# Kernel optimization log

Measured on AMD Instinct MI355X. Metric: run time of the kernel, lower is better.

Reference implementation:

```python
import jax, jax.numpy as jnp
from jax import lax


D_MODEL = 2048
BATCH = 4
SEQ = 4096
DEPTH = 1

N_META = 16
POOL_WINDOWS = (2, 4, 8, 16)
POOL_GROUP = 256
POOL_WIDTH = POOL_GROUP * len(POOL_WINDOWS)
MLA_HEADS = 16
Q_LORA = 512
KV_LORA = 512
QK_NOPE = 128
QK_ROPE = 64
V_DIM = 128
QK_DIM = QK_NOPE + QK_ROPE
MLA_WIDTH = MLA_HEADS * V_DIM
ROPE_THETA = 10000.0
SOFTMAX_SCALE = QK_DIM ** -0.5
D_FF = 5632
Q_BLOCK = 128
EPS = 1e-6
SPLITS = (POOL_WIDTH,
          POOL_WIDTH + Q_LORA,
          POOL_WIDTH + Q_LORA + KV_LORA,
          POOL_WIDTH + Q_LORA + KV_LORA + QK_ROPE,
          POOL_WIDTH + Q_LORA + KV_LORA + QK_ROPE + D_MODEL)
IN_COLS = POOL_WIDTH + Q_LORA + KV_LORA + QK_ROPE + 2 * D_MODEL


def _rmsnorm(x, gain):
    x32 = x.astype(jnp.float32)
    y = x32 * lax.rsqrt(jnp.mean(x32 * x32, axis=-1, keepdims=True) + EPS)
    return (y * gain.astype(jnp.float32)).astype(x.dtype)


def _swiglu(h, w_gu, w_down):
    g, u = jnp.split(h @ w_gu, 2, axis=-1)
    return (jax.nn.silu(g) * u) @ w_down


def _rope_tables(L, dtype):
    pos = jnp.arange(L, dtype=jnp.float32)
    inv = ROPE_THETA ** (-jnp.arange(0, QK_ROPE, 2, dtype=jnp.float32) / QK_ROPE)
    ang = pos[:, None] * inv[None, :]
    ang = jnp.concatenate([ang, ang], axis=-1)
    return jnp.cos(ang).astype(dtype), jnp.sin(ang).astype(dtype)


def _rotate(x, cos, sin):
    x1, x2 = jnp.split(x, 2, axis=-1)
    return x * cos + jnp.concatenate([-x2, x1], axis=-1) * sin


def _multiscale_pool(u, pool_w, pool_scale):
    B, L, _ = u.shape
    u32 = u.astype(jnp.float32)
    cs = jnp.concatenate([jnp.zeros_like(u32[:, :1]), jnp.cumsum(u32, axis=1)], axis=1)
    hi = jnp.arange(1, L + 1)
    outs = []
    for g, w in enumerate(POOL_WINDOWS):
        csg = cs[..., g * POOL_GROUP:(g + 1) * POOL_GROUP]
        lo = jnp.maximum(hi - w, 0)
        cnt = (hi - lo).astype(jnp.float32)[None, :, None]
        mean = (csg[:, hi] - csg[:, lo]) / cnt
        outs.append(mean - u32[..., g * POOL_GROUP:(g + 1) * POOL_GROUP])
    d = jnp.stack(outs, axis=2).astype(u.dtype)
    y = jnp.einsum('blgc,gcd->blgd', d, pool_w).reshape(B, L, POOL_WIDTH)
    return y * pool_scale


def _attend_block(q_blk, q_pos, k, v, k_pos):
    s = jnp.einsum('bqhd,bkhd->bhqk', q_blk, k, preferred_element_type=jnp.float32) * SOFTMAX_SCALE
    mask = k_pos[None, :] <= q_pos[:, None]
    s = jnp.where(mask[None, None], s, jnp.float32(-1e30))
    p = jax.nn.softmax(s, axis=-1).astype(v.dtype)
    return jnp.einsum('bhqk,bkhd->bqhd', p, v)


def _mla(c_q, c_kv, k_rope, q_a_norm, w_q_b, kv_a_norm, w_kv_b, cos, sin):
    B, L, _ = c_q.shape
    q = (_rmsnorm(c_q, q_a_norm) @ w_q_b).reshape(B, L, MLA_HEADS, QK_DIM)
    q_nope, q_pe = jnp.split(q, [QK_NOPE], axis=-1)
    q_pe = _rotate(q_pe, cos[:, None, :], sin[:, None, :])
    kv = (_rmsnorm(c_kv, kv_a_norm) @ w_kv_b).reshape(B, L, MLA_HEADS, QK_NOPE + V_DIM)
    k_nope, v = jnp.split(kv, [QK_NOPE], axis=-1)
    k_pe = _rotate(k_rope, cos, sin)
    q = jnp.concatenate([q_nope, q_pe], axis=-1)
    k = jnp.concatenate([k_nope, jnp.broadcast_to(k_pe[:, :, None, :], (B, L, MLA_HEADS, QK_ROPE))], axis=-1)
    pos = jnp.arange(L)
    o_meta = _attend_block(q[:, :N_META], pos[:N_META], k[:, :N_META], v[:, :N_META], pos[:N_META])
    n_blk = (L - N_META) // Q_BLOCK
    q_real = q[:, N_META:].reshape(B, n_blk, Q_BLOCK, MLA_HEADS, QK_DIM).transpose(1, 0, 2, 3, 4)
    pos_real = pos[N_META:].reshape(n_blk, Q_BLOCK)
    o_real = lax.map(lambda a: _attend_block(a[0], a[1], k, v, pos), (q_real, pos_real))
    o_real = o_real.transpose(1, 0, 2, 3, 4).reshape(B, L - N_META, MLA_HEADS, V_DIM)
    o = jnp.concatenate([o_meta, o_real], axis=1)
    return o.reshape(B, L, MLA_WIDTH)


def _hybrid_mixer(h, w_in, pool_w, pool_scale, w_pool_o, q_a_norm, w_q_b, kv_a_norm, w_kv_b,
                  w_mla_o, w_out, cos, sin):
    z = h @ w_in
    u_pool, c_q, c_kv, k_rope, g_pool, g_mla = jnp.split(z, SPLITS, axis=-1)
    y_pool = _multiscale_pool(u_pool, pool_w, pool_scale) @ w_pool_o
    y_mla = _mla(c_q, c_kv, k_rope, q_a_norm, w_q_b, kv_a_norm, w_kv_b, cos, sin) @ w_mla_o
    y = jax.nn.sigmoid(g_pool) * y_pool + jax.nn.sigmoid(g_mla) * y_mla
    return y @ w_out


def setup_inputs(seed: int = 0) -> dict:
    key = jax.random.key(seed)
    ks = jax.random.split(key, 32)

    def dense(k, shape, fan_in):
        return jax.random.normal(k, shape, jnp.float32) * (fan_in ** -0.5)

    def gain(k, shape):
        return 1.0 + 0.1 * jax.random.normal(k, shape, jnp.float32)

    return {
        'x': jax.random.normal(ks[0], (BATCH, SEQ, D_MODEL), jnp.float32),
        'meta_tokens': jax.random.normal(ks[1], (N_META, D_MODEL), jnp.float32),
        'norm_ffn1_pre': gain(ks[2], (DEPTH, D_MODEL)),
        'norm_ffn1_post': gain(ks[3], (DEPTH, D_MODEL)),
        'ffn1_w_gu': dense(ks[4], (DEPTH, D_MODEL, 2 * D_FF), D_MODEL),
        'ffn1_w_down': dense(ks[5], (DEPTH, D_FF, D_MODEL), D_FF),
        'norm_mix_pre': gain(ks[6], (DEPTH, D_MODEL)),
        'norm_mix_post': gain(ks[7], (DEPTH, D_MODEL)),
        'w_in': dense(ks[8], (DEPTH, D_MODEL, IN_COLS), D_MODEL),
        'pool_w': dense(ks[9], (DEPTH, len(POOL_WINDOWS), POOL_GROUP, POOL_GROUP), POOL_GROUP),
        'pool_scale': gain(ks[10], (DEPTH, POOL_WIDTH)),
        'w_pool_o': dense(ks[11], (DEPTH, POOL_WIDTH, D_MODEL), POOL_WIDTH),
        'q_a_norm': gain(ks[12], (DEPTH, Q_LORA)),
        'w_q_b': dense(ks[13], (DEPTH, Q_LORA, MLA_HEADS * QK_DIM), Q_LORA),
        'kv_a_norm': gain(ks[14], (DEPTH, KV_LORA)),
        'w_kv_b': dense(ks[15], (DEPTH, KV_LORA, MLA_HEADS * (QK_NOPE + V_DIM)), KV_LORA),
        'w_mla_o': dense(ks[16], (DEPTH, MLA_WIDTH, D_MODEL), MLA_WIDTH),
        'w_out': dense(ks[17], (DEPTH, D_MODEL, D_MODEL), D_MODEL),
        'norm_ffn2_pre': gain(ks[18], (DEPTH, D_MODEL)),
        'norm_ffn2_post': gain(ks[19], (DEPTH, D_MODEL)),
        'ffn2_w_gu': dense(ks[20], (DEPTH, D_MODEL, 2 * D_FF), D_MODEL),
        'ffn2_w_down': dense(ks[21], (DEPTH, D_FF, D_MODEL), D_FF),
    }


def reference(x, meta_tokens, norm_ffn1_pre, norm_ffn1_post, ffn1_w_gu, ffn1_w_down,
              norm_mix_pre, norm_mix_post, w_in, pool_w, pool_scale, w_pool_o,
              q_a_norm, w_q_b, kv_a_norm, w_kv_b, w_mla_o, w_out,
              norm_ffn2_pre, norm_ffn2_post, ffn2_w_gu, ffn2_w_down):
    B = x.shape[0]
    meta = jnp.broadcast_to(meta_tokens.astype(x.dtype)[None], (B, N_META, D_MODEL))
    h = jnp.concatenate([meta, x], axis=1)
    L = h.shape[1]
    cos, sin = _rope_tables(L, h.dtype)
    for i in range(DEPTH):
        h = h + 0.5 * _rmsnorm(_swiglu(_rmsnorm(h, norm_ffn1_pre[i]), ffn1_w_gu[i], ffn1_w_down[i]),
                               norm_ffn1_post[i])
        m = _hybrid_mixer(_rmsnorm(h, norm_mix_pre[i]), w_in[i], pool_w[i], pool_scale[i], w_pool_o[i],
                          q_a_norm[i], w_q_b[i], kv_a_norm[i], w_kv_b[i], w_mla_o[i], w_out[i], cos, sin)
        h = h + _rmsnorm(m, norm_mix_post[i])
        h = h + 0.5 * _rmsnorm(_swiglu(_rmsnorm(h, norm_ffn2_pre[i]), ffn2_w_gu[i], ffn2_w_down[i]),
                               norm_ffn2_post[i])
    return h[:, N_META:]
```

## Files before the change

### kernel.hip

```cpp
#include <hip/hip_runtime.h>
#include <hip/hip_cooperative_groups.h>
#include <cstdio>
#include <cstdint>
namespace cg = cooperative_groups;

#ifndef MK_SINGLE
#define MK_SINGLE 1
#endif

#ifndef DUP_ATTN
#define DUP_ATTN 0
#endif
#ifndef DUP_SYNC
#define DUP_SYNC 0
#endif
#ifndef DUP_P1
#define DUP_P1 0
#endif
#ifndef DUP_EW
#define DUP_EW 0
#endif
#define LAS __attribute__((address_space(3)))
typedef unsigned short bf16_t;
typedef short bf16x8 __attribute__((ext_vector_type(8)));
typedef float f32x4 __attribute__((ext_vector_type(4)));
typedef float f32x16 __attribute__((ext_vector_type(16)));
typedef unsigned u32x4 __attribute__((ext_vector_type(4)));
typedef unsigned u32x2 __attribute__((ext_vector_type(2)));
typedef float f32x2 __attribute__((ext_vector_type(2)));
typedef __bf16 bf16x2_t __attribute__((ext_vector_type(2)));

constexpr int M = 16384, DM = 2048, DFF = 5632, NGU = 2 * DFF, SEQ = 4096, NB = 4, NMETA = 16, LP = 4160, NH = 16;
constexpr int QW = 3072;
constexpr float EPS = 1e-6f;
constexpr float QSCALE = 0.10411754627697264f;
constexpr int NPH = 14;

constexpr size_t MiB = 1u << 20;
constexpr size_t WS_COS = 1 * MiB, WS_SIN = 2 * MiB, WS_SSQ = 3 * MiB, WS_RSTD1 = 5 * MiB;
constexpr size_t WS_A1M = 6 * MiB, WS_ACT1M = 6 * MiB + 256 * 1024, WS_D1MP = 6 * MiB + 512 * 1024  , WS_A2M = 7 * MiB + 256 * 1024,
                 WS_ZLOM = 7 * MiB + 512 * 1024, WS_KRM = 7 * MiB + 768 * 1024, WS_CKVNM = 7 * MiB + 832 * 1024;
constexpr size_t WS_KPE = 8 * MiB;
constexpr size_t WS_WIN = 11 * MiB, WS_WKR = 35 * MiB, WS_PWS = 35 * MiB + 512 * 1024, WS_WPO = 36 * MiB, WS_WF = 40 * MiB, WS_WQB = 44 * MiB,
                 WS_WK = 47 * MiB, WS_WV = 49 * MiB, WS_WMO = 51 * MiB, WS_WOUT = 59 * MiB;
constexpr size_t WS_WGU = 67 * MiB, WS_WD = 111 * MiB;
constexpr size_t WS_DPOOL = 67 * MiB, WS_CQN = 99 * MiB, WS_CKVN = 115 * MiB;
constexpr size_t WS_A = 133 * MiB, WS_ACT = 197 * MiB, WS_D1 = 373 * MiB, WS_T = 437 * MiB;
constexpr size_t WS_ZLO = 197 * MiB;
constexpr size_t WS_KN = 133 * MiB, WS_VT = 198 * MiB, WS_Q = 263 * MiB;
constexpr size_t WS_Y = 133 * MiB, WS_MM = 197 * MiB, WS_D2 = 373 * MiB;
constexpr size_t WS_END = 501 * MiB;

constexpr int LDS_BYTES = 147456;

__device__ __forceinline__ unsigned pk2(float lo, float hi) { f32x2 v = {lo, hi}; bf16x2_t b = __builtin_convertvector(v, bf16x2_t); return __builtin_bit_cast(unsigned, b); }
__device__ __forceinline__ float bflo(unsigned u) { return __uint_as_float(u << 16); }
__device__ __forceinline__ float bfhi(unsigned u) { return __uint_as_float(u & 0xffff0000u); }
template <int CTRL> __device__ __forceinline__ float dpp_f(float v) { return __int_as_float(__builtin_amdgcn_update_dpp(0, __float_as_int(v), CTRL, 0xF, 0xF, true)); }
__device__ __forceinline__ float xsum_rows(float v) {
    { auto r = __builtin_amdgcn_permlane16_swap(__float_as_uint(v), __float_as_uint(v), false, false); v = __uint_as_float(r[0]) + __uint_as_float(r[1]); }
    { auto r = __builtin_amdgcn_permlane32_swap(__float_as_uint(v), __float_as_uint(v), false, false); v = __uint_as_float(r[0]) + __uint_as_float(r[1]); }
    return v;
}
__device__ __forceinline__ float wave_sum(float v) {
    v += dpp_f<0xB1>(v);
    v += dpp_f<0x4E>(v);
    v += dpp_f<0x141>(v);
    v += dpp_f<0x140>(v);
    return xsum_rows(v);
}
__device__ __forceinline__ float fsigmoid(float x) { return __builtin_amdgcn_rcpf(1.f + __expf(-x)); }
__device__ __forceinline__ float fsilu(float x) { return x * fsigmoid(x); }
__device__ __forceinline__ u32x4 pack8(const f32x4 a, const f32x4 b) { u32x4 w; w.x = pk2(a[0], a[1]); w.y = pk2(a[2], a[3]); w.z = pk2(b[0], b[1]); w.w = pk2(b[2], b[3]); return w; }
__device__ __forceinline__ void unpack8(const u32x4 w, float (&f)[8]) {
    f[0] = bflo(w.x); f[1] = bfhi(w.x); f[2] = bflo(w.y); f[3] = bfhi(w.y); f[4] = bflo(w.z); f[5] = bfhi(w.z); f[6] = bflo(w.w); f[7] = bfhi(w.w);
}

__device__ __forceinline__ size_t vt_idx(int b, int r, int pos) { return ((((size_t)(b * NH + (r >> 7)) * 65 + (pos >> 6)) * 128 + (r & 127)) << 6) + (pos & 63); }

namespace pg8 {
constexpr int BM = 256, BK = 64, HALF = 128, HTB = HALF * BK * 2, STAGE_BYTES = 8 * HTB, NXCD = 8, WGM = 4;
__host__ __device__ __forceinline__ int lds_byte(int r, int c) { const int st = (r >> 4) * 2 + (c >> 5), rr = r & 15, cc = c & 31, ob = rr * 64 + cc * 2; return st * 1024 + (ob ^ (((ob >> 9) & 1) << 5)); }
__host__ __device__ __forceinline__ void stage_rc(int b, int& R, int& C) { const int st = b / 1024, sb = b % 1024, swz = sb ^ (((sb >> 9) & 1) << 5); R = (st >> 1) * 16 + swz / 64; C = (st & 1) * 32 + (swz % 64) / 2; }
__host__ __device__ __forceinline__ int perm32(int rho) { const int n = rho >> 4, i = rho & 15; return 8 * (i >> 2) + 4 * n + (i & 3); }

struct Unit { int pm, pn; };
struct Gemm { const bf16_t* A; const bf16_t* Bt; int lda, ldb, K, a_pn_off, kshift, kbig, nM, nN; };

struct StaticOrder {
    int nM, nN, nwg, G, c;
    __device__ void init(int nM_, int nN_, int G_, int c_) { nM = nM_; nN = nN_; nwg = nM * nN; G = G_; c = c_; }
    __device__ bool next(int i, Unit& u) const {
        const long L = (long)i * G + c; if (L >= nwg) return false;
        int wgid = (int)L; { const int q = nwg / NXCD, r = nwg % NXCD, xcd = wgid % NXCD, off = wgid / NXCD; wgid = (xcd < r ? xcd * (q + 1) : r * (q + 1) + (xcd - r) * q) + off; }
        const int nig = WGM * nN, gid = wgid / nig, fm = gid * WGM, gsz = (nM - fm) < WGM ? (nM - fm) : WGM;
        u.pm = fm + ((wgid % nig) % gsz); u.pn = (wgid % nig) / gsz; return true;
    }
};

template <class Epi>
__device__ __forceinline__ void gemm_phase(LAS unsigned char* lds, const Gemm g, const int G, const int cidx, const Epi E) {
    const int tid = threadIdx.x, wid = __builtin_amdgcn_readfirstlane(tid >> 6), lane = tid & 63, wr = wid >> 2, wc = wid & 3, fr = lane & 15, fq = lane >> 4;
// ... 92 lines not shown
#define EPI_ROWS const int row0 = u.pm * BM + wr * 64 + fr
#define EPI_FOR_AM _Pragma("unroll") for (int ai = 0; ai < 2; ++ai) _Pragma("unroll") for (int m = 0; m < 4; ++m)
#define EPI_ROWSCALE(arr, ptr) float arr[2][4]; EPI_FOR_AM arr[ai][m] = (ptr)[row0 + ai * HALF + m * 16]

struct EpiPlain {
    bf16_t* O; int ldc;
    __device__ __forceinline__ void operator()(AccRef acc, const Unit& u, int wr, int wc, int fr, int fq) const {
        EPI_ROWS; const int col0 = u.pn * BM + wc * 32 + 8 * fq;
        EPI_FOR_AM { bf16_t* rp = O + (size_t)(row0 + ai * HALF + m * 16) * ldc + col0;
#pragma unroll
            for (int bj = 0; bj < 2; ++bj) *(u32x4*)(rp + bj * HALF) = pack8(acc[ai][bj][m][0], acc[ai][bj][m][1]); }
    }
};
struct EpiSwiGLU {
    bf16_t* O; const float* rstd;
    __device__ __forceinline__ void operator()(AccRef acc, const Unit& u, int wr, int wc, int fr, int fq) const {
        EPI_ROWS; const int col0 = u.pn * HALF + wc * 32 + 8 * fq;
        EPI_ROWSCALE(rsv, rstd);
        EPI_FOR_AM { f32x4 a, b; const float rs = rsv[ai][m];
#pragma unroll
            for (int j = 0; j < 4; ++j) { a[j] = fsilu(acc[ai][0][m][0][j] * rs) * (acc[ai][1][m][0][j] * rs); b[j] = fsilu(acc[ai][0][m][1][j] * rs) * (acc[ai][1][m][1][j] * rs); }
            *(u32x4*)(O + (size_t)(row0 + ai * HALF + m * 16) * DFF + col0) = pack8(a, b); }
    }
};
struct EpiSsq {
    bf16_t* O; float* ssq;
    __device__ __forceinline__ void operator()(AccRef acc, const Unit& u, int wr, int wc, int fr, int fq) const {
        EPI_ROWS; const int col0 = u.pn * BM + wc * 32 + 8 * fq;
        EPI_FOR_AM { const int row = row0 + ai * HALF + m * 16; bf16_t* rp = O + (size_t)row * DM + col0; float s = 0.f;
#pragma unroll
            for (int bj = 0; bj < 2; ++bj) { const f32x4 v0 = acc[ai][bj][m][0], v1 = acc[ai][bj][m][1];
                s += (v0[0] * v0[0] + v0[1] * v0[1]) + (v0[2] * v0[2] + v0[3] * v0[3]) + (v1[0] * v1[0] + v1[1] * v1[1]) + (v1[2] * v1[2] + v1[3] * v1[3]);
                *(u32x4*)(rp + bj * HALF) = pack8(v0, v1); }
            s = xsum_rows(s);
            if (fq == 0) ssq[(size_t)row * 32 + u.pn * 4 + wc] = s; }
    }
};
struct EpiWin {
    bf16_t* Zlo; bf16_t* Cqkv; bf16_t* Zg; float* ssqc; const float* rstd;
    template <int MODE  >
    __device__ __forceinline__ void body(AccRef acc, const Unit& u, int wr, int wc, int fr, int fq, bf16_t* base, const int ldc, const int pnl) const {
        EPI_ROWS; const int col0 = pnl * BM + wc * 32 + 8 * fq;
        EPI_ROWSCALE(rsv, rstd);
        EPI_FOR_AM { const int row = row0 + ai * HALF + m * 16; const float rs = rsv[ai][m]; bf16_t* rp = base + (size_t)row * ldc + col0; float sq = 0.f;
#pragma unroll
            for (int bj = 0; bj < 2; ++bj) { f32x4 v0 = acc[ai][bj][m][0] * rs, v1 = acc[ai][bj][m][1] * rs;
                if (MODE == 2) {
#pragma unroll
                    for (int j = 0; j < 4; ++j) { v0[j] = fsigmoid(v0[j]); v1[j] = fsigmoid(v1[j]); } }
                if (MODE == 1) sq += (v0[0] * v0[0] + v0[1] * v0[1]) + (v0[2] * v0[2] + v0[3] * v0[3]) + (v1[0] * v1[0] + v1[1] * v1[1]) + (v1[2] * v1[2] + v1[3] * v1[3]);
                *(u32x4*)(rp + bj * HALF) = pack8(v0, v1); }
            if (MODE == 1) { sq = xsum_rows(sq); if (fq == 0) ssqc[(size_t)row * 16 + pnl * 4 + wc] = sq; } }
    }
    __device__ __forceinline__ void operator()(AccRef acc, const Unit& u, int wr, int wc, int fr, int fq) const {
        if (u.pn >= 8) body<2>(acc, u, wr, wc, fr, fq, Zg, 4096, u.pn - 8);
        else if (u.pn >= 4) body<1>(acc, u, wr, wc, fr, fq, Cqkv, 1024, u.pn - 4);
        else body<0>(acc, u, wr, wc, fr, fq, Zlo, 2048, u.pn);
    }
};
struct EpiQ {
    bf16_t* Q; const float* cs; const float* sn; const float* rq;
    __device__ __forceinline__ void operator()(AccRef acc, const Unit& u, int wr, int wc, int fr, int fq) const {
        EPI_ROWS;
        EPI_ROWSCALE(rqv, rq);
        if (u.pn < 8) {
            EPI_FOR_AM { const float qs = QSCALE * rqv[ai][m]; bf16_t* rp = Q + (size_t)(row0 + ai * HALF + m * 16) * QW + wc * 32 + 8 * fq;
#pragma unroll
                for (int bj = 0; bj < 2; ++bj) *(u32x4*)(rp + (2 * u.pn + bj) * 192) = pack8(acc[ai][bj][m][0] * qs, acc[ai][bj][m][1] * qs); }
        } else {
            const int head = 4 * (u.pn - 8) + wc;
#pragma unroll
            for (int am = 0; am < 4; ++am) { const int ai = am >> 1;
                f32x4 cv[2][2], sv[2][2];
#pragma unroll
                for (int mm = 0; mm < 2; ++mm) { const int pos = NMETA + ((row0 + ai * HALF + (2 * (am & 1) + mm) * 16) & (SEQ - 1));
                    cv[mm][0] = *(const f32x4*)(cs + pos * 32 + 8 * fq); cv[mm][1] = *(const f32x4*)(cs + pos * 32 + 8 * fq + 4);
                    sv[mm][0] = *(const f32x4*)(sn + pos * 32 + 8 * fq); sv[mm][1] = *(const f32x4*)(sn + pos * 32 + 8 * fq + 4); }
#pragma unroll
                for (int mm = 0; mm < 2; ++mm) { const int m = 2 * (am & 1) + mm; const int row = row0 + ai * HALF + m * 16; const float qs = QSCALE * rqv[ai][m];
                const f32x4 c0 = cv[mm][0], c1 = cv[mm][1], s0 = sv[mm][0], s1 = sv[mm][1];
                const f32x4 x10 = acc[ai][0][m][0], x11 = acc[ai][0][m][1], x20 = acc[ai][1][m][0], x21 = acc[ai][1][m][1];
                const f32x4 o10 = (x10 * c0 - x20 * s0) * qs, o11 = (x11 * c1 - x21 * s1) * qs;
                const f32x4 o20 = (x20 * c0 + x10 * s0) * qs, o21 = (x21 * c1 + x11 * s1) * qs;
                bf16_t* rp = Q + (size_t)row * QW + head * 192 + 128 + 8 * fq;
                *(u32x4*)(rp) = pack8(o10, o11); *(u32x4*)(rp + 32) = pack8(o20, o21); } }
// ... 40 lines not shown
                for (int bj = 0; bj < 2; ++bj) { float gf[8]; unpack8(gv[m][bj], gf);
                    f32x4 v0 = acc[ai][bj][m][0], v1 = acc[ai][bj][m][1];
#pragma unroll
                    for (int j = 0; j < 4; ++j) { v0[j] *= gf[j]; v1[j] *= gf[4 + j]; }
                    *(u32x4*)(T + (size_t)row * DM + col0 + bj * HALF) = pack8(v0, v1); } } }
    }
};
struct EpiGate2 {
    bf16_t* Y; const bf16_t* T; const bf16_t* Zg;
    __device__ __forceinline__ void operator()(AccRef acc, const Unit& u, int wr, int wc, int fr, int fq) const {
        EPI_ROWS; const int col0 = u.pn * BM + wc * 32 + 8 * fq;
#pragma unroll
        for (int ai = 0; ai < 2; ++ai) {
            u32x4 gv[4][2], tv[4][2];
#pragma unroll
            for (int m = 0; m < 4; ++m)
#pragma unroll
                for (int bj = 0; bj < 2; ++bj) { const int row = row0 + ai * HALF + m * 16;
                    gv[m][bj] = *(const u32x4*)(Zg + (size_t)row * 4096 + 2048 + col0 + bj * HALF); tv[m][bj] = *(const u32x4*)(T + (size_t)row * DM + col0 + bj * HALF); }
#pragma unroll
            for (int m = 0; m < 4; ++m) { const int row = row0 + ai * HALF + m * 16;
#pragma unroll
                for (int bj = 0; bj < 2; ++bj) { float gf[8]; unpack8(gv[m][bj], gf); float tf[8]; unpack8(tv[m][bj], tf);
                    f32x4 v0 = acc[ai][bj][m][0], v1 = acc[ai][bj][m][1];
#pragma unroll
                    for (int j = 0; j < 4; ++j) { v0[j] = tf[j] + v0[j] * gf[j]; v1[j] = tf[4 + j] + v1[j] * gf[4 + j]; }
                    *(u32x4*)(Y + (size_t)row * DM + col0 + bj * HALF) = pack8(v0, v1); } } }
    }
};
}

template <int RB, int CB>
__device__ __forceinline__ void skinny(const bf16_t* A, int lda, const bf16_t* W, int ldw, int cbrows, int K, f32x4 (&acc)[RB][CB], int lane) {
    const int fr = lane & 15, fq = lane >> 4;
    const bf16_t* ap = A + (size_t)fr * lda + fq * 32;
    const bf16_t* wp = W + (size_t)fr * ldw + fq * 32;
#pragma unroll
    for (int rb = 0; rb < RB; ++rb)
#pragma unroll
        for (int cb = 0; cb < CB; ++cb) acc[rb][cb] = (f32x4){0.f, 0.f, 0.f, 0.f};
#pragma clang loop unroll_count((RB * CB == 1) ? 4 : 2)
    for (int k0 = 0; k0 < K; k0 += 128) {
        bf16x8 av[RB][4], wv[CB][4];
#pragma unroll
        for (int rb = 0; rb < RB; ++rb)
#pragma unroll
            for (int e = 0; e < 4; ++e) av[rb][e] = *(const bf16x8*)(ap + (size_t)rb * 16 * lda + k0 + e * 8);
#pragma unroll
        for (int cb = 0; cb < CB; ++cb)
#pragma unroll
            for (int e = 0; e < 4; ++e) wv[cb][e] = *(const bf16x8*)(wp + (size_t)cb * cbrows * ldw + k0 + e * 8);
#pragma unroll
        for (int e = 0; e < 4; ++e)
#pragma unroll
            for (int rb = 0; rb < RB; ++rb)
#pragma unroll
                for (int cb = 0; cb < CB; ++cb) acc[rb][cb] = __builtin_amdgcn_mfma_f32_16x16x32_bf16(wv[cb][e], av[rb][e], acc[rb][cb], 0, 0, 0);
    }
}

__device__ __forceinline__ void transpose_item(const float* W, int ldw, int K, bf16_t* WT, int drow0, int scol0, int k0, LAS float* scr, int lane, const float* kg) {
    float tv[32];
    const float* wsrc = W + (size_t)(k0 + (lane >> 5)) * ldw + scol0 + (lane & 31);
#pragma unroll
    for (int i = 0; i < 32; ++i) tv[i] = wsrc[(size_t)(2 * i) * ldw];
    if (kg) {
#pragma unroll
        for (int i = 0; i < 32; ++i) tv[i] *= kg[k0 + 2 * i + (lane >> 5)]; }
#pragma unroll
    for (int i = 0; i < 32; ++i) scr[(2 * i + (lane >> 5)) * 33 + (lane & 31)] = tv[i];
    asm volatile("s_waitcnt lgkmcnt(0)" ::: "memory");
    const int c = lane & 7;
#pragma unroll
    for (int j = 0; j < 4; ++j) { const int n = (lane >> 3) + 8 * j; const LAS float* s = scr + (8 * c) * 33 + n;
        u32x4 o; o.x = pk2(s[0 * 33], s[1 * 33]); o.y = pk2(s[2 * 33], s[3 * 33]); o.z = pk2(s[4 * 33], s[5 * 33]); o.w = pk2(s[6 * 33], s[7 * 33]);
        *(u32x4*)(WT + (size_t)(drow0 + n) * K + k0 + 8 * c) = o; }
    asm volatile("s_waitcnt lgkmcnt(0)" ::: "memory");
}
__device__ __forceinline__ int srccol(int id, int r0) {
    switch (id) {
    case 0: { const int tile = r0 >> 8, r = r0 & 255; return (r < 128) ? 128 * tile + r : DFF + 128 * tile + (r - 128); }
    case 2: return r0 < 2048 ? r0 : r0 + 64;
    case 3: return 2048 + r0;
    case 4: { const int pn = r0 >> 8, r = r0 & 255, bj = r >> 7, rr = r & 127;
              return pn < 8 ? (2 * pn + bj) * 192 + rr : (4 * (pn - 8) + (rr >> 5)) * 192 + 128 + 32 * bj + (rr & 31); }
    case 5: return (r0 >> 7) * 256 + (r0 & 127);
    case 6: return (r0 >> 7) * 256 + 128 + (r0 & 127);
    default: return r0;
    }
}
__device__ __forceinline__ void conv_matrix(const float* W, int ldw, int K, int nrows, int id, bf16_t* WT, LAS float* scr, int lane, int& it, const int NGW, const float* kg = nullptr) {
    const int nblk = nrows / 32, nitems = (K / 64) * nblk;
    for (; it < nitems; it += NGW) { const int kb = it / nblk, nb = it % nblk; transpose_item(W, ldw, K, WT, 32 * nb, srccol(id, 32 * nb), 64 * kb, scr, lane, kg); }
    it -= nitems;
}

__device__ __forceinline__ void ld_row_f32(const float* p, int lane, f32x4 (&v)[8]) {
#pragma unroll
    for (int j = 0; j < 8; ++j) v[j] = *(const f32x4*)(p + 4 * lane + 256 * j);
}
__device__ __forceinline__ void ld_row_bf16(const bf16_t* p, int lane, f32x4 (&v)[8]) {
#pragma unroll
    for (int j = 0; j < 8; ++j) { const u32x2 w = *(const u32x2*)(p + 4 * lane + 256 * j); v[j] = (f32x4){bflo(w.x), bfhi(w.x), bflo(w.y), bfhi(w.y)}; }
}
__device__ __forceinline__ float row_ssq(const f32x4 (&v)[8]) {
    float s = 0.f;
#pragma unroll
    for (int j = 0; j < 8; ++j) s += (v[j][0] * v[j][0] + v[j][1] * v[j][1]) + (v[j][2] * v[j][2] + v[j][3] * v[j][3]);
    return wave_sum(s);
}
__device__ __forceinline__ void st_row_norm_bf16(bf16_t* dst, const f32x4 (&v)[8], float rstd, const float* gain, int lane) {
#pragma unroll
    for (int j = 0; j < 8; ++j) { const f32x4 g = *(const f32x4*)(gain + 4 * lane + 256 * j); const f32x4 o = v[j] * rstd * g;
        u32x2 w; w.x = pk2(o[0], o[1]); w.y = pk2(o[2], o[3]); *(u32x2*)(dst + 4 * lane + 256 * j) = w; }
}
__device__ __forceinline__ void st_row_bf16(bf16_t* dst, const f32x4 (&v)[8], int lane) {
#pragma unroll
    for (int j = 0; j < 8; ++j) { u32x2 w; w.x = pk2(v[j][0], v[j][1]); w.y = pk2(v[j][2], v[j][3]); *(u32x2*)(dst + 4 * lane + 256 * j) = w; }
}
__device__ __forceinline__ void st_row_scaled_bf16(bf16_t* dst, const f32x4 (&v)[8], float rstd, int lane) {
#pragma unroll
    for (int j = 0; j < 8; ++j) { const f32x4 o = v[j] * rstd; u32x2 w; w.x = pk2(o[0], o[1]); w.y = pk2(o[2], o[3]); *(u32x2*)(dst + 4 * lane + 256 * j) = w; }
}
__device__ __forceinline__ void add_normed_g(f32x4 (&v)[8], const f32x4 (&d)[8], float scale_rstd, const f32x4 (&g)[8]) {
#pragma unroll
    for (int j = 0; j < 8; ++j) v[j] += d[j] * scale_rstd * g[j];
}
__device__ __forceinline__ void add_normed(f32x4 (&v)[8], const f32x4 (&d)[8], float scale_rstd, const float* gain, int lane) {
#pragma unroll
    for (int j = 0; j < 8; ++j) { const f32x4 g = *(const f32x4*)(gain + 4 * lane + 256 * j); v[j] += d[j] * scale_rstd * g; }
}

constexpr int AT_KROW = 400, AT_KBUF = 64 * AT_KROW, AT_VROW = 144, AT_VBUF = 128 * AT_VROW, AT_NST = 3, AT_VOFF = AT_NST * AT_KBUF;
__device__ __forceinline__ int crow(int r, int hi) { return (r & 3) + 8 * (r >> 2) + 4 * hi; }
__device__ __forceinline__ void attn_unit(const int b, const int h, const int qb, const bf16_t* Q, bf16_t* Od, const int ldo, const int hso, const bf16_t* __restrict__ Kn, const bf16_t* __restrict__ Kpe, const bf16_t* __restrict__ Vt, LAS unsigned char* lds) {
    const int tid = threadIdx.x, lane = tid & 63, r32 = lane & 31, hi = lane >> 5; const int wid = __builtin_amdgcn_readfirstlane(tid >> 6);
    const int qrow = b * SEQ + qb * 256 + wid * 32 + r32;
    const int qpos0 = NMETA + qb * 256 + wid * 32, qpos = qpos0 + r32;
    bf16x8 qf[12];
#pragma unroll
    for (int d0 = 0; d0 < 12; ++d0) qf[d0] = *(const bf16x8*)(Q + (size_t)qrow * QW + h * 192 + d0 * 16 + hi * 8);
    f32x16 o[4];
#pragma unroll
    for (int i = 0; i < 4; ++i)
#pragma unroll
        for (int r = 0; r < 16; ++r) o[i][r] = 0.f;
    float mrun = -1e30f, lrun = 0.f;
    const int NT = 4 * qb + 5;
    const int kr0 = tid >> 4, kc0 = tid & 15;
    const int pr = tid >> 3, pc = tid & 7;
    const int vr0 = tid >> 3, vc0 = tid & 7;
    const int vso = (vc0 >> 1) * 32 + (vc0 & 1) * 8;
    const unsigned kno = (unsigned)((b * LP + kr0) * DM + h * 128 + kc0 * 8);
    const unsigned kpo = (unsigned)((b * LP + pr) * 64 + pc * 8);
    const unsigned vto = (unsigned)((((b * NH + h) * 65) * 128 + vr0) * 64 + vc0 * 8);
    u32x4 kreg[2], preg, vreg[2];
    f32x16 s0, s1;
#define AT_LOAD(t) do { kreg[0] = *(const u32x4*)(Kn + (kno + (unsigned)(64 * (t)) * DM)); kreg[1] = *(const u32x4*)(Kn + (kno + (unsigned)(64 * (t) + 32) * DM)); \
        preg = *(const u32x4*)(Kpe + (kpo + (unsigned)(64 * (t)) * 64)); vreg[0] = *(const u32x4*)(Vt + (vto + (unsigned)(8192 * (t)))); vreg[1] = *(const u32x4*)(Vt + (vto + (unsigned)(4096 + 8192 * (t)))); } while (0)
#define AT_STORE(stg) do { LAS unsigned char* kb_ = lds + (stg) * AT_KBUF; LAS unsigned char* vb_ = lds + AT_VOFF + (stg) * AT_VBUF; \
        *(LAS u32x4*)(kb_ + kr0 * AT_KROW + kc0 * 16) = kreg[0]; *(LAS u32x4*)(kb_ + (kr0 + 32) * AT_KROW + kc0 * 16) = kreg[1]; \
        *(LAS u32x4*)(kb_ + pr * AT_KROW + 256 + pc * 16) = preg; \
        *(LAS u32x2*)(vb_ + vr0 * AT_VROW + vso) = (u32x2){vreg[0].x, vreg[0].y}; *(LAS u32x2*)(vb_ + vr0 * AT_VROW + vso + 16) = (u32x2){vreg[0].z, vreg[0].w}; \
        *(LAS u32x2*)(vb_ + (vr0 + 64) * AT_VROW + vso) = (u32x2){vreg[1].x, vreg[1].y}; *(LAS u32x2*)(vb_ + (vr0 + 64) * AT_VROW + vso + 16) = (u32x2){vreg[1].z, vreg[1].w}; } while (0)
#define AT_QK(stg, tt) do { \
        _Pragma("unroll") for (int r = 0; r < 16; ++r) { s0[r] = 0.f; s1[r] = 0.f; } \
        const LAS unsigned char* kb = lds + (stg) * AT_KBUF + r32 * AT_KROW + hi * 16; \
        _Pragma("unroll") for (int d0 = 0; d0 < 12; ++d0) { \
            const bf16x8 a0 = *(const LAS bf16x8*)(kb + d0 * 32), a1 = *(const LAS bf16x8*)(kb + 32 * AT_KROW + d0 * 32); \
            s0 = __builtin_amdgcn_mfma_f32_32x32x16_bf16(a0, qf[d0], s0, 0, 0, 0); \
            s1 = __builtin_amdgcn_mfma_f32_32x32x16_bf16(a1, qf[d0], s1, 0, 0, 0); \
            } \
        if (64 * (tt) + 63 > qpos0) { \
            _Pragma("unroll") for (int r = 0; r < 16; ++r) { const int kv = 64 * (tt) + crow(r, hi); if (kv > qpos) s0[r] = -1e30f; if (kv + 32 > qpos) s1[r] = -1e30f; } } \
    } while (0)
#define AT_SPV(stg) do { \
        float mx = fmaxf(s0[0], s1[0]); \
        _Pragma("unroll") for (int r = 1; r < 16; ++r) mx = fmaxf(mx, fmaxf(s0[r], s1[r])); \
        { auto rr_ = __builtin_amdgcn_permlane32_swap(__float_as_uint(mx), __float_as_uint(mx), false, false); mx = fmaxf(__uint_as_float(rr_[0]), __uint_as_float(rr_[1])); } \
        const float mnew = fmaxf(mrun, mx), alpha = __builtin_amdgcn_exp2f(mrun - mnew); mrun = mnew; \
        float rs = 0.f; \
        _Pragma("unroll") for (int r = 0; r < 16; ++r) { s0[r] = __builtin_amdgcn_exp2f(s0[r] - mnew); s1[r] = __builtin_amdgcn_exp2f(s1[r] - mnew); rs += s0[r] + s1[r]; } \
        lrun = lrun * alpha + rs; \
        if (__builtin_amdgcn_ballot_w64(alpha != 1.0f) != 0ull) { \
            _Pragma("unroll") for (int i = 0; i < 4; ++i) _Pragma("unroll") for (int r = 0; r < 16; ++r) o[i][r] *= alpha; } \
        bf16x8 pf[4]; \
        { u32x4 w; \
          w.x = pk2(s0[0], s0[1]); w.y = pk2(s0[2], s0[3]); w.z = pk2(s0[4], s0[5]); w.w = pk2(s0[6], s0[7]); pf[0] = __builtin_bit_cast(bf16x8, w); \
          w.x = pk2(s0[8], s0[9]); w.y = pk2(s0[10], s0[11]); w.z = pk2(s0[12], s0[13]); w.w = pk2(s0[14], s0[15]); pf[1] = __builtin_bit_cast(bf16x8, w); \
          w.x = pk2(s1[0], s1[1]); w.y = pk2(s1[2], s1[3]); w.z = pk2(s1[4], s1[5]); w.w = pk2(s1[6], s1[7]); pf[2] = __builtin_bit_cast(bf16x8, w); \
          w.x = pk2(s1[8], s1[9]); w.y = pk2(s1[10], s1[11]); w.z = pk2(s1[12], s1[13]); w.w = pk2(s1[14], s1[15]); pf[3] = __builtin_bit_cast(bf16x8, w); } \
        const LAS unsigned char* vb = lds + AT_VOFF + (stg) * AT_VBUF + r32 * AT_VROW + hi * 16; \
        _Pragma("unroll") for (int db = 0; db < 4; ++db) _Pragma("unroll") for (int kb4 = 0; kb4 < 4; ++kb4) { \
            const u32x4 vv = *(const LAS u32x4*)(vb + db * 32 * AT_VROW + kb4 * 32); \
            o[db] = __builtin_amdgcn_mfma_f32_32x32x16_bf16(__builtin_bit_cast(bf16x8, vv), pf[kb4], o[db], 0, 0, 0); \
            } \
    } while (0)
    if (wid >= 4) __builtin_amdgcn_s_setprio(1);
    AT_LOAD(0);
#pragma unroll
    for (int d0 = 0; d0 < 12; ++d0) asm volatile("" : "+v"(qf[d0]));
    AT_STORE(0);
    __syncthreads();
    int st_prev = 2, st_cur = 0, st_next = 1;
    const int tlast = (qpos0 + 31) >> 6;
#define AT_ROT() do { st_prev = st_cur; st_cur = st_next; st_next = (st_next == AT_NST - 1) ? 0 : st_next + 1; } while (0)
#ifndef AT_PINGPONG
#define AT_PINGPONG 0
#endif
    if (!AT_PINGPONG || wid < 4) {
#pragma clang loop unroll(disable)
        for (int t = 0; t < NT + AT_PINGPONG; ++t) {
            if (t + 1 < NT) AT_LOAD(t + 1);
            if (t <= tlast) { AT_QK(st_cur, t); AT_SPV(st_cur); }
            if (t + 1 < NT) AT_STORE(st_next);
            __syncthreads();
            AT_ROT();
        }
    } else {
#pragma clang loop unroll(disable)
        for (int t = 0; t <= NT; ++t) {
            if (t >= 1 && t - 1 <= tlast) AT_SPV(st_prev);
            asm volatile("" ::: "memory");
            if (t + 1 < NT) AT_LOAD(t + 1);
            if (t <= tlast) AT_QK(st_cur, t);
            if (t + 1 < NT) AT_STORE(st_next);
            __syncthreads();
            AT_ROT();
        }
    }
#undef AT_ROT
#undef AT_LOAD
#undef AT_STORE
#undef AT_QK
#undef AT_SPV
// ... 190 lines not shown
        pg8::EpiSwiGLU E{ACT, RSTD1X};
        pg8::gemm_phase(lds, g, G, bx, E);
        if (DUP_P1) pg8::gemm_phase(lds, g, G, bx, E);
        for (int it = gw; it < DFF / 16; it += NGW) {
            const int c0 = 16 * it, wrow = 256 * (c0 >> 7) + (c0 & 127);
            f32x4 acc[1][2]; skinny<1, 2>(A1M, DM, WGU + (size_t)wrow * DM, DM, 128, DM, acc, lane);
            const int fr = lane & 15, fq = lane >> 4; u32x2 w;
            w.x = pk2(fsilu(acc[0][0][0]) * acc[0][1][0], fsilu(acc[0][0][1]) * acc[0][1][1]); w.y = pk2(fsilu(acc[0][0][2]) * acc[0][1][2], fsilu(acc[0][0][3]) * acc[0][1][3]);
            *(u32x2*)(ACT1M + (size_t)fr * DFF + c0 + 4 * fq) = w;
        }
    }
    SEAM(1);
    if (IN(2)) {
        pg8::Gemm g{ACT, WD, DFF, DFF, DFF, 0, 30, 0, M / 256, DM / 256};
        pg8::EpiSsq E{D1, SSQ};
        pg8::gemm_phase(lds, g, G, bx, E);
        for (int it = gw; it < 512; it += NGW) {
            const int cb = it & 127, ks = it >> 7;
            f32x4 acc[1][1]; skinny<1, 1>(ACT1M + ks * 1408, DFF, WD + (size_t)(16 * cb) * DFF + ks * 1408, DFF, 16, 1408, acc, lane);
            const int fr = lane & 15, fq = lane >> 4;
            *(f32x4*)(D1MP + (size_t)ks * 16 * DM + (size_t)fr * DM + 16 * cb + 4 * fq) = acc[0][0];
        }
    }
    SEAM(2);
    if (IN(3)) {
        for (int it = gw; it < 2048; it += NGW) {
            const int n0 = (it >> 4) * 16, g = (it >> 2) & 3, cq = it & 3, fr = lane & 15, fq = lane >> 4;
            f32x4 acc[1][4]; skinny<1, 4>(WPO + (size_t)n0 * 1024 + 256 * g, 1024, PWS + (size_t)(256 * g + 64 * cq) * 256, 256, 16, 256, acc, lane);
#pragma unroll
            for (int cb = 0; cb < 4; ++cb) { u32x2 w; w.x = pk2(acc[0][cb][0], acc[0][cb][1]); w.y = pk2(acc[0][cb][2], acc[0][cb][3]);
                *(u32x2*)(WF + (size_t)(n0 + fr) * 1024 + 256 * g + 64 * cq + 16 * cb + 4 * fq) = w; }
        }
#ifndef NO_P3ROWS
        f32x4 gp3[8]; ld_row_f32(args.in[3], lane, gp3);
        for (int m = gw; m < M + NMETA; m += NGW) {
            f32x4 v[8], d[8]; const bool ism = m >= M; float rstd1;
            if (!ism) {
                ld_row_bf16(AB + (size_t)m * DM, lane, v); ld_row_bf16(D1 + (size_t)m * DM, lane, d);
                const float ss = wave_sum(lane < 32 ? SSQ[(size_t)m * 32 + lane] : 0.f);
                rstd1 = rsqrtf(ss * (1.f / DM) + EPS);
            } else {
                const int mm = m - M; ld_row_f32(meta + (size_t)mm * DM, lane, v);
                ld_row_f32(D1MP + (size_t)mm * DM, lane, d);
                for (int ks = 1; ks < 4; ++ks) {
#pragma unroll
                    for (int j = 0; j < 8; ++j) d[j] += *(const f32x4*)(D1MP + (size_t)ks * 16 * DM + (size_t)mm * DM + 4 * lane + 256 * j);
                    asm volatile("" ::: "memory"); }
                rstd1 = rsqrtf(row_ssq(d) * (1.f / DM) + EPS);
            }
            add_normed_g(v, d, 0.5f * rstd1, gp3);
            if (!ism) st_row_bf16(D1 + (size_t)m * DM, v, lane);
            const float rstd = rsqrtf(row_ssq(v) * (1.f / DM) + EPS);
            if (ism) st_row_scaled_bf16(A2M + (size_t)(m - M) * DM, v, rstd, lane);
            else if (lane == 0) RSTD2[m] = rstd;
        }
#endif
    }
    SEAM(3);
    if (IN(4)) {
        pg8::Gemm g{D1, WIN, DM, DM, DM, 0, 30, 0, M / 256, 6144 / 256};
        pg8::EpiWin E{ZLO, CQKV, ZG, SSQC, RSTD2};
        pg8::gemm_phase(lds, g, G, bx, E);
        for (int it = gw; it < 100; it += NGW) {
            const bf16_t* w; int ocol; bool kr = false;
            if (it < 64) { w = WIN + (size_t)(16 * it) * DM; ocol = 16 * it; }
            else if (it < 96) { w = WIN + (size_t)(1536 + 16 * (it - 64)) * DM; ocol = 1536 + 16 * (it - 64); }
            else { w = WKR + (size_t)(16 * (it - 96)) * DM; ocol = 16 * (it - 96); kr = true; }
            f32x4 acc[1][1]; skinny<1, 1>(A2M, DM, w, DM, 16, DM, acc, lane);
            const int fr = lane & 15, fq = lane >> 4;
            if (kr) *(f32x4*)(KRM + fr * 64 + ocol + 4 * fq) = acc[0][0];
            else { u32x2 o; o.x = pk2(acc[0][0][0], acc[0][0][1]); o.y = pk2(acc[0][0][2], acc[0][0][3]); *(u32x2*)(ZLOM + (size_t)fr * DM + ocol + 4 * fq) = o; }
        }
    }
    SEAM(4);
    if (IN(5)) {
        for (int it = gw; it < M / 32; it += NGW) {
            f32x4 acc[2][4]; skinny<2, 4>(D1 + (size_t)(32 * it) * DM, DM, WKR, DM, 16, DM, acc, lane);
            const int fr = lane & 15, fq = lane >> 4;
#pragma unroll
            for (int rb = 0; rb < 2; ++rb) { const int row = 32 * it + 16 * rb + fr; const int pos = NMETA + (row & (SEQ - 1)); const size_t kr = (size_t)(row >> 12) * LP + pos; const float rs = RSTD2[row];
#pragma unroll
                for (int cb = 0; cb < 2; ++cb) { const int dd = 16 * cb + 4 * fq; const f32x4 c = *(const f32x4*)(COS + pos * 32 + dd), s = *(const f32x4*)(SIN + pos * 32 + dd);
                    const f32x4 x1 = acc[rb][cb] * rs, x2 = acc[rb][cb + 2] * rs; const f32x4 o1 = x1 * c - x2 * s, o2 = x2 * c + x1 * s;
// ... 76 lines not shown
    if (IN(7)) {
#ifndef NO_ATTN
        for (int v = vcu; v < 256; v += G) {
            const int bh = v >> 2, j = v & 3, b = bh >> 4, h = bh & 15;
#if DUP_ATTN
            attn_unit(b, h, 15 - j, QB, DPOOL, DM, 128, KN, KPE, VT, lds);
            attn_unit(b, h, 8 + j, QB, DPOOL, DM, 128, KN, KPE, VT, lds);
            attn_unit(b, h, 7 - j, QB, DPOOL, DM, 128, KN, KPE, VT, lds);
            attn_unit(b, h, j, QB, DPOOL, DM, 128, KN, KPE, VT, lds);
#endif
#pragma clang loop unroll(disable)
            for (int ui = 0; ui < 4; ++ui) { const int qb = (ui == 0) ? 15 - j : (ui == 1) ? 8 + j : (ui == 2) ? 7 - j : j;
                attn_unit(b, h, qb, QB, QB, QW, 192, KN, KPE, VT, lds); }
        }
#endif
    }
    SEAM(7);
    if (IN(8)) {
        pg8::Gemm g{QB, WMO, QW, DM, DM, 0, 1, 384, M / 256, DM / 256};
        pg8::EpiGate2 E{YB, TB, ZG};
        pg8::gemm_phase(lds, g, G, bx, E);
    }
    SEAM(8);
    if (IN(9)) {
        pg8::Gemm g{YB, WOUT, DM, DM, DM, 0, 30, 0, M / 256, DM / 256};
        pg8::EpiSsq E{MMB, SSQ};
        pg8::gemm_phase(lds, g, G, bx, E);
    }
    SEAM(9);
    if (IN(10)) {
        { int it = gw;
          conv_matrix(args.in[20], NGU, DM, NGU, 0, WGU, scr, lane, it, NGW, args.in[18]);
          conv_matrix(args.in[21], DM, DFF, DM, 1, WD, scr, lane, it, NGW); }
        f32x4 gp10[8]; ld_row_f32(args.in[7], lane, gp10);
        for (int m = gw; m < M; m += NGW) {
            f32x4 v[8], d[8]; ld_row_bf16(D1 + (size_t)m * DM, lane, v);
            ld_row_bf16(MMB + (size_t)m * DM, lane, d);
            const float ss = wave_sum(lane < 32 ? SSQ[(size_t)m * 32 + lane] : 0.f);
            add_normed_g(v, d, rsqrtf(ss * (1.f / DM) + EPS), gp10);
            st_row_bf16(TB + (size_t)m * DM, v, lane);
            const float rstd = rsqrtf(row_ssq(v) * (1.f / DM) + EPS);
            if (lane == 0) RSTD3[m] = rstd;
        }
    }
    SEAM(10);
    if (IN(11)) {
        pg8::Gemm g{TB, WGU, DM, DM, DM, 0, 30, 0, M / 256, NGU / 256};
        pg8::EpiSwiGLU E{ACT, RSTD3};
        pg8::gemm_phase(lds, g, G, bx, E);
    }
    SEAM(11);
    if (IN(12)) {
        pg8::Gemm g{ACT, WD, DFF, DFF, DFF, 0, 30, 0, M / 256, DM / 256};
        pg8::EpiSsq E{D2, SSQ};
        pg8::gemm_phase(lds, g, G, bx, E);
    }
    SEAM(12);
    if (IN(13)) {
        f32x4 gp13[8]; ld_row_f32(args.in[19], lane, gp13);
        for (int m = gw; m < M; m += NGW) {
            f32x4 v[8], d[8]; ld_row_bf16(TB + (size_t)m * DM, lane, v); ld_row_bf16(D2 + (size_t)m * DM, lane, d);
            const float ss = wave_sum(lane < 32 ? SSQ[(size_t)m * 32 + lane] : 0.f);
            add_normed_g(v, d, 0.5f * rsqrtf(ss * (1.f / DM) + EPS), gp13);
#pragma unroll
            for (int j = 0; j < 8; ++j) *(f32x4*)(out + (size_t)m * DM + 4 * lane + 256 * j) = v[j];
        }
    }
#undef IN
#undef SEAM
#undef vcu
#undef gw
#undef NGW
#undef gt
#undef NGT
#undef scr
#undef COS
#undef SIN
#undef SSQ
#undef SSQC
#undef RSTD1X
#undef RSTD2
#undef RSTD3
#undef RSTDQ
#undef RSTDKV
#undef A1M
#undef ACT1M
#undef D1MP
#undef A2M
#undef ZLOM
#undef KRM
#undef CKVNM
#undef KPE
#undef WIN
#undef WKR
#undef PWS
#undef WPO
// ... 51 lines not shown
```

Baseline: 3.355 ms.

## Replace DPP reductions with shuffles, double-buffer skinny GEMM, reload gains per row

Swaps the DPP/permlane wave reductions for generic __shfl_xor butterflies, both in the full wave sum and in the epilogue row sums. Rewrites the skinny GEMM loop as an explicit two-stage register double buffer with a chunk size that depends on tile count. Drops the hoisted per-wave gain registers in the elementwise row phases in favour of loading the gain from memory on every row. It also moves the Q-fragment register barrier in attention to sit just after the loads. This mixes several unrelated local tweaks, some of which look like partial reverts of earlier optimisations; shuffles go through LDS permute hardware and are likely slower than DPP.

```diff
diff --git a/kernel.hip b/kernel.hip
--- a/kernel.hip
+++ b/kernel.hip
@@ -56,18 +56,10 @@
 __device__ __forceinline__ unsigned pk2(float lo, float hi) { f32x2 v = {lo, hi}; bf16x2_t b = __builtin_convertvector(v, bf16x2_t); return __builtin_bit_cast(unsigned, b); }
 __device__ __forceinline__ float bflo(unsigned u) { return __uint_as_float(u << 16); }
 __device__ __forceinline__ float bfhi(unsigned u) { return __uint_as_float(u & 0xffff0000u); }
-template <int CTRL> __device__ __forceinline__ float dpp_f(float v) { return __int_as_float(__builtin_amdgcn_update_dpp(0, __float_as_int(v), CTRL, 0xF, 0xF, true)); }
-__device__ __forceinline__ float xsum_rows(float v) {
-    { auto r = __builtin_amdgcn_permlane16_swap(__float_as_uint(v), __float_as_uint(v), false, false); v = __uint_as_float(r[0]) + __uint_as_float(r[1]); }
-    { auto r = __builtin_amdgcn_permlane32_swap(__float_as_uint(v), __float_as_uint(v), false, false); v = __uint_as_float(r[0]) + __uint_as_float(r[1]); }
+__device__ __forceinline__ float wave_sum(float v) {
+#pragma unroll
+    for (int o = 1; o < 64; o <<= 1) v += __shfl_xor(v, o);
     return v;
-}
-__device__ __forceinline__ float wave_sum(float v) {
-    v += dpp_f<0xB1>(v);
-    v += dpp_f<0x4E>(v);
-    v += dpp_f<0x141>(v);
-    v += dpp_f<0x140>(v);
-    return xsum_rows(v);
 }
 __device__ __forceinline__ float fsigmoid(float x) { return __builtin_amdgcn_rcpf(1.f + __expf(-x)); }
 __device__ __forceinline__ float fsilu(float x) { return x * fsigmoid(x); }
@@ -226,7 +218,7 @@
             for (int bj = 0; bj < 2; ++bj) { const f32x4 v0 = acc[ai][bj][m][0], v1 = acc[ai][bj][m][1];
                 s += (v0[0] * v0[0] + v0[1] * v0[1]) + (v0[2] * v0[2] + v0[3] * v0[3]) + (v1[0] * v1[0] + v1[1] * v1[1]) + (v1[2] * v1[2] + v1[3] * v1[3]);
                 *(u32x4*)(rp + bj * HALF) = pack8(v0, v1); }
-            s = xsum_rows(s);
+            s += __shfl_xor(s, 16); s += __shfl_xor(s, 32);
             if (fq == 0) ssq[(size_t)row * 32 + u.pn * 4 + wc] = s; }
     }
 };
@@ -244,7 +236,7 @@
                     for (int j = 0; j < 4; ++j) { v0[j] = fsigmoid(v0[j]); v1[j] = fsigmoid(v1[j]); } }
                 if (MODE == 1) sq += (v0[0] * v0[0] + v0[1] * v0[1]) + (v0[2] * v0[2] + v0[3] * v0[3]) + (v1[0] * v1[0] + v1[1] * v1[1]) + (v1[2] * v1[2] + v1[3] * v1[3]);
                 *(u32x4*)(rp + bj * HALF) = pack8(v0, v1); }
-            if (MODE == 1) { sq = xsum_rows(sq); if (fq == 0) ssqc[(size_t)row * 16 + pnl * 4 + wc] = sq; } }
+            if (MODE == 1) { sq += __shfl_xor(sq, 16); sq += __shfl_xor(sq, 32); if (fq == 0) ssqc[(size_t)row * 16 + pnl * 4 + wc] = sq; } }
     }
     __device__ __forceinline__ void operator()(AccRef acc, const Unit& u, int wr, int wc, int fr, int fq) const {
         if (u.pn >= 8) body<2>(acc, u, wr, wc, fr, fq, Zg, 4096, u.pn - 8);
@@ -351,31 +343,34 @@
 
 template <int RB, int CB>
 __device__ __forceinline__ void skinny(const bf16_t* A, int lda, const bf16_t* W, int ldw, int cbrows, int K, f32x4 (&acc)[RB][CB], int lane) {
+    constexpr int CH = (RB * CB >= 8) ? 64 : 128, NE = CH / 32;
     const int fr = lane & 15, fq = lane >> 4;
-    const bf16_t* ap = A + (size_t)fr * lda + fq * 32;
-    const bf16_t* wp = W + (size_t)fr * ldw + fq * 32;
+    const bf16_t* ap = A + (size_t)fr * lda + fq * (CH / 4);
+    const bf16_t* wp = W + (size_t)fr * ldw + fq * (CH / 4);
 #pragma unroll
     for (int rb = 0; rb < RB; ++rb)
 #pragma unroll
         for (int cb = 0; cb < CB; ++cb) acc[rb][cb] = (f32x4){0.f, 0.f, 0.f, 0.f};
-#pragma clang loop unroll_count((RB * CB == 1) ? 4 : 2)
-    for (int k0 = 0; k0 < K; k0 += 128) {
-        bf16x8 av[RB][4], wv[CB][4];
-#pragma unroll
-        for (int rb = 0; rb < RB; ++rb)
-#pragma unroll
-            for (int e = 0; e < 4; ++e) av[rb][e] = *(const bf16x8*)(ap + (size_t)rb * 16 * lda + k0 + e * 8);
-#pragma unroll
-        for (int cb = 0; cb < CB; ++cb)
-#pragma unroll
-            for (int e = 0; e < 4; ++e) wv[cb][e] = *(const bf16x8*)(wp + (size_t)cb * cbrows * ldw + k0 + e * 8);
-#pragma unroll
-        for (int e = 0; e < 4; ++e)
-#pragma unroll
-            for (int rb = 0; rb < RB; ++rb)
-#pragma unroll
-                for (int cb = 0; cb < CB; ++cb) acc[rb][cb] = __builtin_amdgcn_mfma_f32_16x16x32_bf16(wv[cb][e], av[rb][e], acc[rb][cb], 0, 0, 0);
-    }
+    bf16x8 a0[RB][NE], w0[CB][NE], a1[RB][NE], w1[CB][NE];
+#define SK_LOAD(av, wv, kk) do { \
+        _Pragma("unroll") for (int rb = 0; rb < RB; ++rb) _Pragma("unroll") for (int e = 0; e < NE; ++e) av[rb][e] = *(const bf16x8*)(ap + (size_t)rb * 16 * lda + (kk) + e * 8); \
+        _Pragma("unroll") for (int cb = 0; cb < CB; ++cb) _Pragma("unroll") for (int e = 0; e < NE; ++e) wv[cb][e] = *(const bf16x8*)(wp + (size_t)cb * cbrows * ldw + (kk) + e * 8); } while (0)
+#define SK_MMA(av, wv) do { \
+        _Pragma("unroll") for (int e = 0; e < NE; ++e) _Pragma("unroll") for (int rb = 0; rb < RB; ++rb) _Pragma("unroll") for (int cb = 0; cb < CB; ++cb) \
+            acc[rb][cb] = __builtin_amdgcn_mfma_f32_16x16x32_bf16(wv[cb][e], av[rb][e], acc[rb][cb], 0, 0, 0); } while (0)
+    SK_LOAD(a0, w0, 0); SK_LOAD(a1, w1, CH);
+    int k = 2 * CH;
+#pragma clang loop unroll(disable)
+    for (; k + CH < K; k += 2 * CH) {
+        SK_MMA(a0, w0); SK_LOAD(a0, w0, k);
+        SK_MMA(a1, w1); SK_LOAD(a1, w1, k + CH);
+    }
+    SK_MMA(a0, w0);
+    if (k < K) SK_LOAD(a0, w0, k);
+    SK_MMA(a1, w1);
+    if (k < K) SK_MMA(a0, w0);
+#undef SK_LOAD
+#undef SK_MMA
 }
 
 __device__ __forceinline__ void transpose_item(const float* W, int ldw, int K, bf16_t* WT, int drow0, int scol0, int k0, LAS float* scr, int lane, const float* kg) {
@@ -441,10 +436,6 @@
 #pragma unroll
     for (int j = 0; j < 8; ++j) { const f32x4 o = v[j] * rstd; u32x2 w; w.x = pk2(o[0], o[1]); w.y = pk2(o[2], o[3]); *(u32x2*)(dst + 4 * lane + 256 * j) = w; }
 }
-__device__ __forceinline__ void add_normed_g(f32x4 (&v)[8], const f32x4 (&d)[8], float scale_rstd, const f32x4 (&g)[8]) {
-#pragma unroll
-    for (int j = 0; j < 8; ++j) v[j] += d[j] * scale_rstd * g[j];
-}
 __device__ __forceinline__ void add_normed(f32x4 (&v)[8], const f32x4 (&d)[8], float scale_rstd, const float* gain, int lane) {
 #pragma unroll
     for (int j = 0; j < 8; ++j) { const f32x4 g = *(const f32x4*)(gain + 4 * lane + 256 * j); v[j] += d[j] * scale_rstd * g; }
@@ -459,6 +450,8 @@
     bf16x8 qf[12];
 #pragma unroll
     for (int d0 = 0; d0 < 12; ++d0) qf[d0] = *(const bf16x8*)(Q + (size_t)qrow * QW + h * 192 + d0 * 16 + hi * 8);
+#pragma unroll
+    for (int d0 = 0; d0 < 12; ++d0) asm volatile("" : "+v"(qf[d0]));
     f32x16 o[4];
 #pragma unroll
     for (int i = 0; i < 4; ++i)
@@ -516,10 +509,7 @@
             } \
     } while (0)
     if (wid >= 4) __builtin_amdgcn_s_setprio(1);
-    AT_LOAD(0);
-#pragma unroll
-    for (int d0 = 0; d0 < 12; ++d0) asm volatile("" : "+v"(qf[d0]));
-    AT_STORE(0);
+    AT_LOAD(0); AT_STORE(0);
     __syncthreads();
     int st_prev = 2, st_cur = 0, st_next = 1;
     const int tlast = (qpos0 + 31) >> 6;
@@ -776,7 +766,6 @@
                 *(u32x2*)(WF + (size_t)(n0 + fr) * 1024 + 256 * g + 64 * cq + 16 * cb + 4 * fq) = w; }
         }
 #ifndef NO_P3ROWS
-        f32x4 gp3[8]; ld_row_f32(args.in[3], lane, gp3);
         for (int m = gw; m < M + NMETA; m += NGW) {
             f32x4 v[8], d[8]; const bool ism = m >= M; float rstd1;
             if (!ism) {
@@ -792,7 +781,7 @@
                     asm volatile("" ::: "memory"); }
                 rstd1 = rsqrtf(row_ssq(d) * (1.f / DM) + EPS);
             }
-            add_normed_g(v, d, 0.5f * rstd1, gp3);
+            add_normed(v, d, 0.5f * rstd1, args.in[3], lane);
             if (!ism) st_row_bf16(D1 + (size_t)m * DM, v, lane);
             const float rstd = rsqrtf(row_ssq(v) * (1.f / DM) + EPS);
             if (ism) st_row_scaled_bf16(A2M + (size_t)(m - M) * DM, v, rstd, lane);
@@ -935,12 +924,11 @@
         { int it = gw;
           conv_matrix(args.in[20], NGU, DM, NGU, 0, WGU, scr, lane, it, NGW, args.in[18]);
           conv_matrix(args.in[21], DM, DFF, DM, 1, WD, scr, lane, it, NGW); }
-        f32x4 gp10[8]; ld_row_f32(args.in[7], lane, gp10);
         for (int m = gw; m < M; m += NGW) {
             f32x4 v[8], d[8]; ld_row_bf16(D1 + (size_t)m * DM, lane, v);
             ld_row_bf16(MMB + (size_t)m * DM, lane, d);
             const float ss = wave_sum(lane < 32 ? SSQ[(size_t)m * 32 + lane] : 0.f);
-            add_normed_g(v, d, rsqrtf(ss * (1.f / DM) + EPS), gp10);
+            add_normed(v, d, rsqrtf(ss * (1.f / DM) + EPS), args.in[7], lane);
             st_row_bf16(TB + (size_t)m * DM, v, lane);
             const float rstd = rsqrtf(row_ssq(v) * (1.f / DM) + EPS);
             if (lane == 0) RSTD3[m] = rstd;
@@ -960,11 +948,10 @@
     }
     SEAM(12);
     if (IN(13)) {
-        f32x4 gp13[8]; ld_row_f32(args.in[19], lane, gp13);
         for (int m = gw; m < M; m += NGW) {
             f32x4 v[8], d[8]; ld_row_bf16(TB + (size_t)m * DM, lane, v); ld_row_bf16(D2 + (size_t)m * DM, lane, d);
             const float ss = wave_sum(lane < 32 ? SSQ[(size_t)m * 32 + lane] : 0.f);
-            add_normed_g(v, d, 0.5f * rsqrtf(ss * (1.f / DM) + EPS), gp13);
+            add_normed(v, d, 0.5f * rsqrtf(ss * (1.f / DM) + EPS), args.in[19], lane);
 #pragma unroll
             for (int j = 0; j < 8; ++j) *(f32x4*)(out + (size_t)m * DM + 4 * lane + 256 * j) = v[j];
         }
```

Result: no change. 3.330 ms, median of 2 (-0.8%).
